# Optimization experiments

Hardware: AMD Instinct MI355X
Metric: run time of the kernel (lower is better)

The kernel has to match this reference:

```python
"""Two-layer hybrid decoder trunk: interleaved forgetting attention (FoX) and multi-head latent attention (MLA).

Each layer uses ONE combined input projection whose columns are split between the layer's
self-mixer head group (3/4 of the width) and a 4-head memory cross-attention group (1/4 of the
width). The two head groups are concatenated and passed through ONE output projection, then a
dense squared-ReLU MLP follows.

Inputs:  x (BATCH, SEQ, D_MODEL) f32, mem (BATCH, 256, D_MODEL) f32, positions (BATCH, SEQ) int32,
         plus all learned parameters (see setup_inputs).
Output:  (BATCH, SEQ, D_MODEL).
"""
import jax, jax.numpy as jnp
from jax import lax

D_MODEL = 4096
BATCH = 4
SEQ = 4096
DEPTH = 2

N_MIXERS = 2
SELF_WIDTH = 3 * D_MODEL // 4
HEAD_DIM = 128
N_SELF_HEADS = SELF_WIDTH // HEAD_DIM
MEM_LEN = 256
N_MEM_HEADS = 4
MEM_HEAD_DIM = (D_MODEL - SELF_WIDTH) // N_MEM_HEADS
MEM_WIDTH = N_MEM_HEADS * MEM_HEAD_DIM
Q_LORA_RANK = 1536
KV_LORA_RANK = 512
QK_NOPE_DIM = 128
QK_ROPE_DIM = 64
V_HEAD_DIM = SELF_WIDTH // N_SELF_HEADS
ROPE_THETA = 10000.0
D_FF = 4 * D_MODEL
Q_BLOCK = 128
NORM_EPS = 1e-6
FOX_IN = 3 * SELF_WIDTH + N_SELF_HEADS + MEM_WIDTH
MLA_IN = Q_LORA_RANK + KV_LORA_RANK + QK_ROPE_DIM + MEM_WIDTH
N_FOX_LAYERS = (DEPTH + N_MIXERS - 1) // N_MIXERS
N_MLA_LAYERS = DEPTH // N_MIXERS


def rms_norm(x, g):
    xf = x.astype(jnp.float32)
    y = xf * lax.rsqrt(jnp.mean(xf * xf, axis=-1, keepdims=True) + NORM_EPS)
    return (y * g.astype(jnp.float32)).astype(x.dtype)


def rope_tables(positions):
    inv_freq = 1.0 / (ROPE_THETA ** (jnp.arange(0, QK_ROPE_DIM, 2, dtype=jnp.float32) / QK_ROPE_DIM))
    ang = positions.astype(jnp.float32)[..., None] * inv_freq
    return jnp.cos(ang)[:, :, None, :], jnp.sin(ang)[:, :, None, :]


def apply_rope(x, cos, sin):
    xf = x.astype(jnp.float32)
    x1, x2 = jnp.split(xf, 2, axis=-1)
    return jnp.concatenate([x1 * cos - x2 * sin, x2 * cos + x1 * sin], axis=-1).astype(x.dtype)


def causal_block_attention(q, k, v, decay_cum=None):
    """Causal softmax attention swept over 128-query blocks.
    q, k: (B, S, H, Dk); v: (B, S, H, Dv); decay_cum: (B, S, H) inclusive cumsum of log forget gates
    (FoX bias logit[t, s] += decay_cum[t] - decay_cum[s]) or None."""
    b, s, h, dk = q.shape
    nb = s // Q_BLOCK
    scale = dk ** -0.5
    q_blocks = jnp.moveaxis(q.reshape(b, nb, Q_BLOCK, h, dk), 1, 0)
    key_pos = jnp.arange(s)
    xs = [jnp.arange(nb), q_blocks]
    if decay_cum is not None:
        key_decay = jnp.transpose(decay_cum, (0, 2, 1))[:, :, None, :]
        xs.append(jnp.moveaxis(decay_cum.reshape(b, nb, Q_BLOCK, h), 1, 0))

    def one_block(args):
        blk, q_blk = args[0], args[1]
        scores = jnp.einsum('bqhd,bkhd->bhqk', q_blk, k).astype(jnp.float32) * scale
        if decay_cum is not None:
            query_decay = jnp.transpose(args[2], (0, 2, 1))[..., None]
            scores = scores + (query_decay - key_decay)
        query_pos = blk * Q_BLOCK + jnp.arange(Q_BLOCK)
        causal = key_pos[None, :] <= query_pos[:, None]
        scores = jnp.where(causal, scores, -jnp.inf)
        probs = jax.nn.softmax(scores, axis=-1).astype(v.dtype)
        return jnp.einsum('bhqk,bkhd->bqhd', probs, v)

    out = lax.map(one_block, tuple(xs))
    return jnp.moveaxis(out, 0, 1).reshape(b, s, h, v.shape[-1])


def memory_branch(q_mem, memq_norm_g, mem_k, mem_v):
    b, s, _ = q_mem.shape
    q = rms_norm(q_mem.reshape(b, s, N_MEM_HEADS, MEM_HEAD_DIM), memq_norm_g)
    scores = jnp.einsum('bqhd,bmhd->bhqm', q, mem_k).astype(jnp.float32) * (MEM_HEAD_DIM ** -0.5)
    probs = jax.nn.softmax(scores, axis=-1).astype(mem_v.dtype)
    return jnp.einsum('bhqm,bmhd->bqhd', probs, mem_v).reshape(b, s, MEM_WIDTH)


def fox_mixer(h, w_in, b_f, q_norm_g, k_norm_g, memq_norm_g, mem_k, mem_v):
    b, s, _ = h.shape
    proj = h @ w_in
    q, k, v, f_logit, q_mem = jnp.split(
        proj, [SELF_WIDTH, 2 * SELF_WIDTH, 3 * SELF_WIDTH, 3 * SELF_WIDTH + N_SELF_HEADS], axis=-1)
    q = rms_norm(q.reshape(b, s, N_SELF_HEADS, HEAD_DIM), q_norm_g)
    k = rms_norm(k.reshape(b, s, N_SELF_HEADS, HEAD_DIM), k_norm_g)
    v = v.reshape(b, s, N_SELF_HEADS, HEAD_DIM)
    log_f = jax.nn.log_sigmoid((f_logit + b_f).astype(jnp.float32))
    decay_cum = jnp.cumsum(log_f, axis=1)
    o_self = causal_block_attention(q, k, v, decay_cum).reshape(b, s, SELF_WIDTH)
    o_mem = memory_branch(q_mem, memq_norm_g, mem_k, mem_v)
    return jnp.concatenate([o_self, o_mem], axis=-1)


def mla_mixer(h, cos, sin, w_in, q_a_norm_g, w_q_b, kv_a_norm_g, w_kv_b, q_norm_g, k_norm_g,
              memq_norm_g, mem_k, mem_v):
    b, s, _ = h.shape
    proj = h @ w_in
    c_q, c_kv, k_rope, q_mem = jnp.split(
        proj, [Q_LORA_RANK, Q_LORA_RANK + KV_LORA_RANK, Q_LORA_RANK + KV_LORA_RANK + QK_ROPE_DIM], axis=-1)
    q = (rms_norm(c_q, q_a_norm_g) @ w_q_b).reshape(b, s, N_SELF_HEADS, QK_NOPE_DIM + QK_ROPE_DIM)
    kv = (rms_norm(c_kv, kv_a_norm_g) @ w_kv_b).reshape(b, s, N_SELF_HEADS, QK_NOPE_DIM + V_HEAD_DIM)
    k_nope, v = jnp.split(kv, [QK_NOPE_DIM], axis=-1)
    k_rope = jnp.broadcast_to(k_rope[:, :, None, :], (b, s, N_SELF_HEADS, QK_ROPE_DIM))
    k = jnp.concatenate([k_nope, k_rope], axis=-1)
    q = rms_norm(q, q_norm_g)
    k = rms_norm(k, k_norm_g)
    q = jnp.concatenate([q[..., :QK_NOPE_DIM], apply_rope(q[..., QK_NOPE_DIM:], cos, sin)], axis=-1)
    k = jnp.concatenate([k[..., :QK_NOPE_DIM], apply_rope(k[..., QK_NOPE_DIM:], cos, sin)], axis=-1)
    o_self = causal_block_attention(q, k, v).reshape(b, s, SELF_WIDTH)
    o_mem = memory_branch(q_mem, memq_norm_g, mem_k, mem_v)
    return jnp.concatenate([o_self, o_mem], axis=-1)


def _dense(key, shape, fan_in):
    return jax.random.normal(key, shape, jnp.float32) * (fan_in ** -0.5)


def _gain(key, shape):
    return 1.0 + 0.02 * jax.random.normal(key, shape, jnp.float32)


def setup_inputs(seed: int = 0) -> dict:
    key = jax.random.key(seed)
    ks = jax.random.split(key, 24)
    nf, nm = N_FOX_LAYERS, N_MLA_LAYERS
    positions = (jax.random.randint(ks[2], (BATCH, 1), 0, 1024, dtype=jnp.int32)
                 + jnp.arange(SEQ, dtype=jnp.int32)[None, :])
    return {
        "x": jax.random.normal(ks[0], (BATCH, SEQ, D_MODEL), jnp.float32),
        "mem": jax.random.normal(ks[1], (BATCH, MEM_LEN, D_MODEL), jnp.float32),
        "positions": positions,
        "mem_norm_g": _gain(ks[3], (D_MODEL,)),
        "w_mem_kv": _dense(ks[4], (D_MODEL, 2 * MEM_WIDTH), D_MODEL),
        "mem_k_norm_g": _gain(ks[5], (MEM_HEAD_DIM,)),
        "attn_norm_g": _gain(ks[6], (DEPTH, D_MODEL)),
        "memq_norm_g": _gain(ks[7], (DEPTH, MEM_HEAD_DIM)),
        "w_o": _dense(ks[8], (DEPTH, D_MODEL, D_MODEL), D_MODEL),
        "mlp_norm_g": _gain(ks[9], (DEPTH, D_MODEL)),
        "w_up": _dense(ks[10], (DEPTH, D_MODEL, D_FF), D_MODEL),
        "w_down": _dense(ks[11], (DEPTH, D_FF, D_MODEL), D_FF),
        "fox_w_in": _dense(ks[12], (nf, D_MODEL, FOX_IN), D_MODEL),
        "fox_b_f": 2.0 + 0.5 * jax.random.normal(ks[13], (nf, N_SELF_HEADS), jnp.float32),
        "fox_q_norm_g": _gain(ks[14], (nf, HEAD_DIM)),
        "fox_k_norm_g": _gain(ks[15], (nf, HEAD_DIM)),
        "mla_w_in": _dense(ks[16], (nm, D_MODEL, MLA_IN), D_MODEL),
        "mla_q_a_norm_g": _gain(ks[17], (nm, Q_LORA_RANK)),
        "mla_w_q_b": _dense(ks[18], (nm, Q_LORA_RANK, N_SELF_HEADS * (QK_NOPE_DIM + QK_ROPE_DIM)), Q_LORA_RANK),
        "mla_kv_a_norm_g": _gain(ks[19], (nm, KV_LORA_RANK)),
        "mla_w_kv_b": _dense(ks[20], (nm, KV_LORA_RANK, N_SELF_HEADS * (QK_NOPE_DIM + V_HEAD_DIM)), KV_LORA_RANK),
        "mla_q_norm_g": _gain(ks[21], (nm, QK_NOPE_DIM + QK_ROPE_DIM)),
        "mla_k_norm_g": _gain(ks[22], (nm, QK_NOPE_DIM + QK_ROPE_DIM)),
    }


def reference(x, mem, positions, mem_norm_g, w_mem_kv, mem_k_norm_g, attn_norm_g, memq_norm_g, w_o,
              mlp_norm_g, w_up, w_down, fox_w_in, fox_b_f, fox_q_norm_g, fox_k_norm_g, mla_w_in,
              mla_q_a_norm_g, mla_w_q_b, mla_kv_a_norm_g, mla_w_kv_b, mla_q_norm_g, mla_k_norm_g):
    b, m, _ = mem.shape
    mem_k, mem_v = jnp.split(rms_norm(mem, mem_norm_g) @ w_mem_kv, 2, axis=-1)
    mem_k = rms_norm(mem_k.reshape(b, m, N_MEM_HEADS, MEM_HEAD_DIM), mem_k_norm_g)
    mem_v = mem_v.reshape(b, m, N_MEM_HEADS, MEM_HEAD_DIM)
    cos, sin = rope_tables(positions)
    for layer in range(DEPTH):
        j = layer // N_MIXERS
        h = rms_norm(x, attn_norm_g[layer])
        if layer % N_MIXERS == 0:
            mixed = fox_mixer(h, fox_w_in[j], fox_b_f[j], fox_q_norm_g[j], fox_k_norm_g[j],
                              memq_norm_g[layer], mem_k, mem_v)
        else:
            mixed = mla_mixer(h, cos, sin, mla_w_in[j], mla_q_a_norm_g[j], mla_w_q_b[j],
                              mla_kv_a_norm_g[j], mla_w_kv_b[j], mla_q_norm_g[j], mla_k_norm_g[j],
                              memq_norm_g[layer], mem_k, mem_v)
        x = x + mixed @ w_o[layer]
        h = rms_norm(x, mlp_norm_g[layer])
        x = x + jnp.square(jax.nn.relu(h @ w_up[layer])) @ w_down[layer]
    return x
```

## Files before the change

### kernel.hip

```cpp
#include <hip/hip_runtime.h>
#include <cstdio>
#include <cstdint>
#include <cstring>

#define LAS __attribute__((address_space(3)))
#define GAS __attribute__((address_space(1)))
typedef unsigned short bf16;
typedef short bf16x8 __attribute__((ext_vector_type(8)));
typedef short s16x4 __attribute__((ext_vector_type(4)));
typedef float f32x2 __attribute__((ext_vector_type(2)));
typedef float f32x4 __attribute__((ext_vector_type(4)));
typedef float f32x8 __attribute__((ext_vector_type(8)));
typedef float f32x16 __attribute__((ext_vector_type(16)));
typedef unsigned u32x4 __attribute__((ext_vector_type(4)));
typedef unsigned u32x2 __attribute__((ext_vector_type(2)));

#ifndef HID_BLK
#define HID_BLK 1
#endif
#ifndef A_BLK
#define A_BLK 1
#endif
constexpr int NB = 4, SEQ = 4096, T = NB * SEQ, DM = 4096, NH = 24, FF = 16384, MLEN = 256, MT = NB * MLEN, NMH = 4;
constexpr int FOX_SRC = 10264, FOXN = 10496;
// ... 134 lines not shown
        if constexpr (ALIGN_EPI) { if (wr == 1) PG8_BAR; }
    }
    PG8_WAIT_V(0);
    if constexpr (!ALIGN_EPI) { if (wr == 0) PG8_BAR; }
    PG8_BAR;
#undef PG8_SA
#undef PG8_SB
#undef PG8_STAGE
#undef PG8_LDA
#undef PG8_LDB
#undef PG8_MMA
#undef PG8_WAIT_V
#undef PG8_WAIT_L
#undef PG8_BAR
#undef PG8_SCHED
}
}
using pg8::Unit;

typedef f32x4 Acc[2][2][4][2];
__device__ __forceinline__ float red_fq(float s) {
    s += __int_as_float(__builtin_amdgcn_ds_swizzle(__float_as_int(s), 0x401F));
    auto rr = __builtin_amdgcn_permlane32_swap(__float_as_uint(s), __float_as_uint(s), false, false);
    return __uint_as_float(rr[0]) + __uint_as_float(rr[1]);
}
__device__ __forceinline__ float ss4(f32x4 a) { return (a[0] * a[0] + a[1] * a[1]) + (a[2] * a[2] + a[3] * a[3]); }
__device__ __forceinline__ u32x4 pack8(f32x4 a, f32x4 b) { u32x4 w; w.x = pg8::cvt_pk_bf16(a[0], a[1]); w.y = pg8::cvt_pk_bf16(a[2], a[3]); w.z = pg8::cvt_pk_bf16(b[0], b[1]); w.w = pg8::cvt_pk_bf16(b[2], b[3]); return w; }
__device__ __forceinline__ f32x4 ld4(const float* p) { return *(const f32x4*)p; }
__device__ __forceinline__ float logsig(float z) { return fminf(z, 0.f) - log1pf(expf(-fabsf(z))); }

struct EpiFoxIn {
    static constexpr bool PERM = true;
    bf16 *Q, *QM; size_t qkv_stride; float *qss, *kss, *mqss, *logf;
    const float *gq, *gk, *gmq, *gmk, *bfg; const LAS float* rtab; int rbase;
    __device__ __forceinline__ void operator()(const Acc& acc, const Unit& u, int wr, int wc, int fr, int fq) const {
        const int pn = u.pn, rowb = u.pm * 256 + wr * 64 + fr, cw = wc * 32 + 8 * fq;
        if (pn < 36) {
            const int sec = pn / 12, hp = pn - sec * 12;
            bf16* base = Q + (size_t)sec * qkv_stride; float* ssb = sec ? kss : qss;
            f32x4 g0 = (f32x4){1.f, 1.f, 1.f, 1.f}, g1 = g0;
            if (sec == 0) { g0 = ld4(gq + cw) * ld4(gk + cw); g1 = ld4(gq + cw + 4) * ld4(gk + cw + 4); }
#pragma unroll
            for (int ai = 0; ai < 2; ++ai)
#pragma unroll
                for (int m = 0; m < 4; ++m) { const int row = rowb + ai * 128 + m * 16; const float rs = rtab[row - rbase];
#pragma unroll
                    for (int bj = 0; bj < 2; ++bj) { const int head = 2 * hp + bj; f32x4 v0 = acc[ai][bj][m][0] * rs, v1 = acc[ai][bj][m][1] * rs;
                        if (sec < 2) { const float s = red_fq(ss4(v0) + ss4(v1)); if (fq == 0) ssb[((size_t)row * NH + head) * 4 + wc] = s; }
                        if (sec == 0) { v0 = v0 * g0; v1 = v1 * g1; }
                        *(u32x4*)(base + ((size_t)head * T + row) * 128 + cw) = pack8(v0, v1); } }
        } else if (pn < 40) {
            const int mh = pn - 36; f32x4 g[2][2];
#pragma unroll
            for (int bj = 0; bj < 2; ++bj) { const int d = 128 * bj + cw; g[bj][0] = ld4(gmq + d) * ld4(gmk + d); g[bj][1] = ld4(gmq + d + 4) * ld4(gmk + d + 4); }
#pragma unroll
            for (int ai = 0; ai < 2; ++ai)
#pragma unroll
                for (int m = 0; m < 4; ++m) { const int row = rowb + ai * 128 + m * 16; const float rs = rtab[row - rbase];
                    f32x4 v[2][2]; float s = 0.f;
#pragma unroll
                    for (int bj = 0; bj < 2; ++bj) { v[bj][0] = acc[ai][bj][m][0] * rs; v[bj][1] = acc[ai][bj][m][1] * rs; s += ss4(v[bj][0]) + ss4(v[bj][1]); }
                    s = red_fq(s); if (fq == 0) mqss[((size_t)row * NMH + mh) * 4 + wc] = s;
#pragma unroll
                    for (int bj = 0; bj < 2; ++bj) *(u32x4*)(QM + ((size_t)mh * T + row) * 256 + 128 * bj + cw) = pack8(v[bj][0] * g[bj][0], v[bj][1] * g[bj][1]); }
        } else {
            if (wc == 0 && fq < 3) {
                const f32x4 b0 = ld4(bfg + 8 * fq), b1 = ld4(bfg + 8 * fq + 4);
#pragma unroll
                for (int ai = 0; ai < 2; ++ai)
#pragma unroll
                    for (int m = 0; m < 4; ++m) { const int row = rowb + ai * 128 + m * 16; const float rs = rtab[row - rbase];
                        const f32x4 v0 = acc[ai][0][m][0] * rs + b0, v1 = acc[ai][0][m][1] * rs + b1;
                        float* lp = logf + ((size_t)(row >> 12) * NH + 8 * fq) * SEQ + (row & (SEQ - 1));
#pragma unroll
                        for (int e = 0; e < 4; ++e) { lp[(size_t)e * SEQ] = logsig(v0[e]); lp[(size_t)(e + 4) * SEQ] = logsig(v1[e]); } }
            }
        }
    }
};
__device__ __forceinline__ void rope8(f32x4& v0, f32x4& v1, const f32x4 g1, const f32x4 g2, const f32x4 cs, const f32x4 sn) {
    const f32x4 x1 = v0 * g1, x2 = v1 * g2; v0 = x1 * cs - x2 * sn; v1 = x2 * cs + x1 * sn;
}
struct EpiMlaIn {
// ... 535 lines not shown
    if (kind == 0) return n;
    if (kind == 1) return n < 9216 ? n : (n < 10240 ? n + 24 : (n < 10264 ? n - 1024 : -1));
    if (kind == 2) return n < 2048 ? n : (n < 3072 ? n + 64 : (n < 3136 ? 2048 + rope_rho(n - 3072) : -1));
    if (kind == 3) { if (n < 3072) return (n >> 7) * 192 + (n & 127); const int m = n - 3072; return (m >> 6) * 192 + 128 + rope_rho(m & 63); }
    { if (n < 3072) return (n >> 7) * 256 + (n & 127); const int m = n - 3072; return (m >> 7) * 256 + 128 + (m & 127); }
}
#define CONV_LOAD(V, it_) do { const int kb_ = (it_) / nblk, nb_ = (it_) - kb_ * nblk; const int sc_ = src4(kind, 32 * nb_ + 4 * g); \
        _Pragma("unroll") for (int i = 0; i < 8; ++i) { const int k_ = 64 * kb_ + 8 * i + kr; \
            V[i] = sc_ >= 0 ? ld4(W + (size_t)k_ * Nsrc + sc_) : (f32x4){0.f, 0.f, 0.f, 0.f}; } } while (0)
#define CONV_EMIT(V, it_) do { const int kb_ = (it_) / nblk, nb_ = (it_) - kb_ * nblk, k0_ = 64 * kb_, n0_ = 32 * nb_; \
        _Pragma("unroll") for (int i = 0; i < 8; ++i) { f32x4 v_ = V[i]; if (gf) v_ = v_ * gf[k0_ + 8 * i + kr]; \
            LAS float* s_ = scr + (8 * i + kr) * 33 + 4 * g; s_[0] = v_[0]; s_[1] = v_[1]; s_[2] = v_[2]; s_[3] = v_[3]; } \
        LDS_WAIT(); asm volatile("" ::: "memory"); \
        _Pragma("unroll") for (int j = 0; j < 4; ++j) { const int n_ = (lane >> 3) + 8 * j; const LAS float* s_ = scr + (8 * c) * 33 + n_; \
            u32x4 o_; o_.x = pg8::cvt_pk_bf16(s_[0 * 33], s_[1 * 33]); o_.y = pg8::cvt_pk_bf16(s_[2 * 33], s_[3 * 33]); o_.z = pg8::cvt_pk_bf16(s_[4 * 33], s_[5 * 33]); o_.w = pg8::cvt_pk_bf16(s_[6 * 33], s_[7 * 33]); \
            *(u32x4*)(WT + (blk ? ((size_t)kb_ * Ndst + (n0_ + n_)) * 64 + 8 * c : (size_t)(n0_ + n_) * K + k0_ + 8 * c)) = o_; } \
        LDS_WAIT(); asm volatile("" ::: "memory"); } while (0)
__device__ __forceinline__ void conv_matrix(const float* W, int K, int Nsrc, int Ndst, int kind, const float* gf, bf16* WT, LAS float* scr, int gw, int NGW, int lane, const int blk = 0) {
    const int nblk = Ndst / 32, nitems = (K / 64) * nblk;
    const int g = lane & 7, kr = lane >> 3, c = lane & 7;
    f32x4 va[8], vb[8];
    int it = gw; if (it >= nitems) return;
    CONV_LOAD(va, it);
    for (;;) {
        const int i1 = it + NGW; if (i1 < nitems) CONV_LOAD(vb, i1);
        CONV_EMIT(va, it);
        if (i1 >= nitems) break;
        const int i2 = i1 + NGW; if (i2 < nitems) CONV_LOAD(va, i2);
        CONV_EMIT(vb, i1);
        if (i2 >= nitems) break;
        it = i2;
    }
}
#undef CONV_LOAD
#undef CONV_EMIT
__device__ __forceinline__ void row_to_bf16_rstd(const float* xrow, bf16* obase, int m, int M, float* rstd, int lane) {
    const f32x4* xr = (const f32x4*)xrow + lane; float s = 0.f; f32x4 v[16];
#pragma unroll
    for (int j = 0; j < 16; ++j) { v[j] = xr[64 * j]; s += ss4(v[j]); }
    s = wave_sum(s);
    if (lane == 0) *rstd = rsqrtf(s * (1.f / DM) + EPS);
#pragma unroll
    for (int j = 0; j < 16; ++j) { u32x2 w; w.x = pg8::cvt_pk_bf16(v[j][0], v[j][1]); w.y = pg8::cvt_pk_bf16(v[j][2], v[j][3]); *(u32x2*)(obase + act_off(m, 256 * j + 4 * lane, M, DM)) = w; }
}
__device__ __forceinline__ void build_rtab(LAS float* tab, const float* src, int np, int rbase, int nrows, float inv_dim, const int wv) {
    int t0 = tid_of(wv); asm volatile("" : "+v"(t0));
    for (int r = t0; r < nrows; r += NWAVES * 64) {
        if (np == 0) { tab[r] = src[rbase + r]; continue; }
        const float* p = src + (size_t)(rbase + r) * np; float s = 0.f;
        for (int i = 0; i < np; i += 4) { const f32x4 v = ld4(p + i); s += (v[0] + v[1]) + (v[2] + v[3]); }
        tab[r] = rsqrtf(s * inv_dim + EPS);
    }
}

struct Args {
    const float *x, *mem; const int* pos; const float *mem_norm_g, *w_mem_kv, *mem_k_norm_g, *attn_norm_g, *memq_norm_g, *w_o, *mlp_norm_g, *w_up, *w_down,
        *fox_w_in, *fox_b_f, *fox_q_norm_g, *fox_k_norm_g, *mla_w_in, *mla_q_a_norm_g, *mla_w_q_b, *mla_kv_a_norm_g, *mla_w_kv_b, *mla_q_norm_g, *mla_k_norm_g;
    float* out; unsigned char* ws;
};
struct ArgsG {
    const GAS float *x, *mem; const GAS int* pos; const GAS float *mem_norm_g, *w_mem_kv, *mem_k_norm_g, *attn_norm_g, *memq_norm_g, *w_o, *mlp_norm_g, *w_up, *w_down,
        *fox_w_in, *fox_b_f, *fox_q_norm_g, *fox_k_norm_g, *mla_w_in, *mla_q_a_norm_g, *mla_w_q_b, *mla_kv_a_norm_g, *mla_w_kv_b, *mla_q_norm_g, *mla_k_norm_g;
    GAS float* out; GAS unsigned char* ws;
};
static_assert(sizeof(ArgsG) == sizeof(Args) && sizeof(Args) == 25 * 8, "argument block");
__device__ __forceinline__ Args to_generic(const ArgsG& g) {
// ... 32 lines not shown
    (void)XB; (void)RSSA; (void)RSSB; (void)COS; (void)SIN; (void)MQSS; (void)QSS; (void)KSS;

    if constexpr ((PHASES >> 0) & 1)
    for (int rep_ = 0; rep_ < REP_P0; ++rep_)
    { PHASE_VARS
        const int vcu = (G % 8 == 0) ? (bx % 8) * (G / 8) + bx / 8 : bx;
        const int gw = vcu * NWAVES + wave, NGW = G * NWAVES;
        LAS float* scr = (LAS float*)(L + wave * 16384);
        conv_matrix(a.fox_w_in, DM, FOX_SRC, FOXN, 1, a.attn_norm_g, (bf16*)(ws + WS_W_FOXIN), scr, gw, NGW, lane, W_BLK);
        if (G != 256) conv_matrix(a.w_o + (size_t)DM * DM, DM, DM, DM, 0, nullptr, (bf16*)(ws + WS_W_O1), scr, gw, NGW, lane, W_BLK);
        conv_matrix(a.w_mem_kv, DM, 2048, 2048, 0, a.mem_norm_g, (bf16*)(ws + WS_W_MEMKV), scr, gw, NGW, lane, W_BLK);
        for (int m = gw; m < T; m += NGW) row_to_bf16_rstd(a.x + (size_t)m * DM, XB, m, T, (float*)(ws + WS_RSTD0) + m, lane);
        for (int m = gw; m < MT; m += NGW) row_to_bf16_rstd(a.mem + (size_t)m * DM, (bf16*)(ws + WS_MEMN), m, MT, (float*)(ws + WS_RSTDM) + m, lane);
        for (int idx = (vcu * NWAVES * 64) + tid; idx < T * 32; idx += G * NWAVES * 64) {
            const int tok = idx >> 5, i = idx & 31;
            const float invf = 1.0f / powf(10000.0f, (float)(2 * i) * (1.0f / 64.0f));
            const float ang = (float)a.pos[tok] * invf; float sn, cs; sincosf(ang, &sn, &cs);
            COS[idx] = cs; SIN[idx] = sn;
        }
    }
    xcd_barrier(bar, wave);

    if constexpr ((PHASES >> 1) & 1)
    for (int rep_ = 0; rep_ < REP_IN; ++rep_)
    { PHASE_VARS if (rep_) __syncthreads();
        build_rtab(TA, (const float*)(ws + WS_RSTD0), 0, rbase, 2048, 0.f, wave);
        build_rtab(TB, (const float*)(ws + WS_RSTDM), 0, 0, MT, 0.f, wave);
        __syncthreads();
        { pg8::Gemm g{(const bf16*)(ws + WS_MEMN), (const bf16*)(ws + WS_W_MEMKV), MT, 2048, DM, W_BLK, A_BLK}; pg8::StaticOrder S; S.init(MT, 2048, G, (bx >= 64 && bx < 96) ? bx - 64 : (1 << 20));
          EpiMemKV E{(bf16*)(ws + WS_MK), (bf16*)(ws + WS_MV), (float*)(ws + WS_MKSS), TB, 0};
          pg8::gemm_phase<EpiMemKV, pg8::StaticOrder, true, true>(L, g, S, E, wave); }
        { pg8::Gemm g{XB, (const bf16*)(ws + WS_W_FOXIN), T, FOXN, DM, W_BLK, A_BLK}; pg8::StaticOrder S; S.init(T, FOXN, G, bx);
          EpiFoxIn E{(bf16*)(ws + WS_FQ), (bf16*)(ws + WS_QM), (WS_FK - WS_FQ) / 2, QSS, KSS, MQSS, (float*)(ws + WS_LOGF),
                     a.fox_q_norm_g, a.fox_k_norm_g, a.memq_norm_g, a.mem_k_norm_g, a.fox_b_f, TA, rbase};
          pg8::gemm_phase<EpiFoxIn, pg8::StaticOrder, true, true>(L, g, S, E, wave); }
        if (G == 256 && bx >= 96) conv_matrix(a.w_up + (size_t)DM * FF, DM, FF, FF, 0, a.mlp_norm_g + DM, (bf16*)(ws + WS_W_UP1), (LAS float*)(L + wave * 16384), (bx - 96) * NWAVES + wave, 160 * NWAVES, lane, W_BLK);
        else if (G != 256) conv_matrix(a.w_up + (size_t)DM * FF, DM, FF, FF, 0, a.mlp_norm_g + DM, (bf16*)(ws + WS_W_UP1), (LAS float*)(L + wave * 16384), bx * NWAVES + wave, G * NWAVES, lane, W_BLK);
    }
    xcd_barrier(bar, wave);

    if constexpr ((PHASES >> 2) & 1)
    for (int rep_ = 0; rep_ < REP_ATT; ++rep_)
    { PHASE_VARS if (rep_) __syncthreads();
        char* al = (char*)lds;
#define P2_CONV() do { const int vcu = (G % 8 == 0) ? (bx % 8) * (G / 8) + bx / 8 : bx; const int gw = vcu * NWAVES + wave, NGW = G * NWAVES; LAS float* scr = (LAS float*)(L + wave * 16384); \
            int lane_c = lane_id(); asm volatile("" : "+v"(lane_c));     \
            __syncthreads(); \
            conv_matrix(a.w_o, DM, DM, DM, 0, nullptr, (bf16*)(ws + WS_W_O0), scr, gw, NGW, lane_c, W_BLK); \
            conv_matrix(a.w_up, DM, FF, FF, 0, a.mlp_norm_g, (bf16*)(ws + WS_W_UP0), scr, gw, NGW, lane_c, W_BLK); \
            conv_matrix(a.w_down, FF, DM, DM, 0, nullptr, (bf16*)(ws + WS_W_DN0), scr, gw, NGW, lane_c, W_BLK); \
            conv_matrix(a.mla_w_in, DM, MLA_SRC, MLAN, 2, a.attn_norm_g + DM, (bf16*)(ws + WS_W_MLAIN), scr, gw, NGW, lane_c, W_BLK); \
            conv_matrix(a.mla_w_q_b, QLR, QBN, QBN, 3, a.mla_q_a_norm_g, (bf16*)(ws + WS_W_QB), scr, gw, NGW, lane_c, W_BLK); \
            conv_matrix(a.mla_w_kv_b, KVLR, KVBN, KVBN, 4, a.mla_kv_a_norm_g, (bf16*)(ws + WS_W_KVB), scr, gw, NGW, lane_c, W_BLK); \
            __syncthreads(); } while (0)
        float skip_th;
        { float gm = 0.f; for (int d = 0; d < 128; d += 4) { const f32x4 g4 = ld4(a.fox_q_norm_g + d) * ld4(a.fox_k_norm_g + d); gm = fmaxf(fmaxf(gm, fmaxf(fabsf(g4[0]), fabsf(g4[1]))), fmaxf(fabsf(g4[2]), fabsf(g4[3]))); }
          skip_th = 34.f * gm + 136.f + 8.f; }
        asm volatile("" : "+v"(skip_th) :: "memory");
        bool conv_done = (rep_ != 0); const int conv_pos = (bx >> 3) & 3;
        if constexpr (ATT_SELF) for (int i = 0;; ++i) {
            if (!conv_done && i == conv_pos) { P2_CONV(); conv_done = true; }
            int Lid = i * G + bx; if (Lid >= 768 * ATT_WRAP) break; Lid = Lid >= 768 ? Lid - 768 : Lid;
            const int xcd = Lid & 7, k = Lid >> 3, bh = xcd * 12 + (k >> 3), x = ((k & 7) + 3 * (k >> 5)) & 7, b = bh / NH, h = bh - b * NH;
            const int nkeys = 256 * (16 - x);
            att::build_decay(al, (const float*)(ws + WS_LOGF) + (size_t)bh * SEQ, nkeys, wave);
            { int tl = tid_of(wave); asm volatile("" : "+v"(tl)); float* RKt = (float*)(al + att::l_rk(128)); const float* kp = KSS + ((size_t)b * SEQ * NH + h) * 4;
              for (int s = tl; s < nkeys; s += NWAVES * 64) { const f32x4 p = ld4(kp + (size_t)s * NH * 4); RKt[s] = rsqrtf(((p[0] + p[1]) + (p[2] + p[3])) * (1.f / 128.f) + EPS) * (0.08838834764831845f * LOG2E); } }
            __syncthreads();
            for (int pass = 0; pass < 2; ++pass) {
                const int qb = pass ? 15 - x : x; const size_t r0 = (size_t)b * SEQ + qb * 256;
                att::Blk B;
                B.Qa = (const bf16*)(ws + WS_FQ) + ((size_t)h * T + r0) * 128; B.Qb = B.Qa;
                B.Ka = (const bf16*)(ws + WS_FK) + ((size_t)h * T + (size_t)b * SEQ) * 128; B.Kb = B.Ka;
                B.V = (const bf16*)(ws + WS_FV) + ((size_t)h * T + (size_t)b * SEQ) * 128;
                B.O = (bf16*)(ws + WS_MIX); B.orow0 = (int)r0; B.ocol0 = h * 128;
                B.qssp = QSS + (r0 * NH + h) * 4;
                B.nkt = 4 * (qb + 1); B.qpos0 = qb * 256;
                { const float* NDLt = (const float*)(al + att::l_dl(128)); const int kt_ = lane_id(); const float ref_ = NDLt[qb * 256];
                  const bool need_ = kt_ < B.nkt && !(ref_ - NDLt[64 * kt_ + 63] > skip_th);
                  const unsigned long long mk_ = __ballot(need_); const int ktmin_ = mk_ ? (int)__builtin_ctzll(mk_) : 0;
                  B.nrun = B.nkt - __builtin_amdgcn_readfirstlane(ktmin_); }
                att::attn_block<128, 128, 4, true, true, true, true, att::Pitch<128, 128, 128, 128, 128, NH * 4>>(al, B, wave);
            }
        }
        if (!conv_done) P2_CONV();
#undef P2_CONV
        if constexpr (ATT_MEM) for (int u_ = bx; u_ < NB * NMH * 16 * ATT_WRAP; u_ += G) { const int u = u_ & 255;
            const int b = u >> 6, mh = (u >> 4) & 3, qb = u & 15; const size_t r0 = (size_t)b * SEQ + qb * 256;
            __syncthreads();
            { int tl = tid_of(wave); asm volatile("" : "+v"(tl)); float* RKt = (float*)(al + att::l_rk(256)); const float* kp = (const float*)(ws + WS_MKSS) + ((size_t)mh * MT + (size_t)b * MLEN) * 4;
              for (int s = tl; s < MLEN; s += NWAVES * 64) { const f32x4 p = ld4(kp + (size_t)s * 4); RKt[s] = rsqrtf(((p[0] + p[1]) + (p[2] + p[3])) * (1.f / 256.f) + EPS) * (0.0625f * LOG2E); } }
            __syncthreads();
            for (int pass = 0; pass < 2; ++pass) {
                att::Blk B;
                B.Qa = (const bf16*)(ws + WS_QM) + ((size_t)mh * T + r0) * 256; B.Qb = B.Qa;
                B.Ka = (const bf16*)(ws + WS_MK) + (size_t)b * MLEN * 1024 + mh * 256; B.Kb = B.Ka;
                B.V = (const bf16*)(ws + WS_MV) + (size_t)b * MLEN * 1024 + mh * 256 + pass * 128;
                B.O = (bf16*)(ws + WS_MIX); B.orow0 = (int)r0; B.ocol0 = 3072 + mh * 256 + pass * 128;
                B.qssp = MQSS + (r0 * NMH + mh) * 4;
                B.nkt = 4; B.nrun = 4; B.qpos0 = 0;
                att::attn_block<256, 256, 4, false, false, false, false, att::Pitch<256, 256, 1024, 1024, 1024, NMH * 4>>(al, B, wave);
            }
        }
    }
    xcd_barrier(bar, wave);

    if constexpr ((PHASES >> 3) & 1)
    for (int rep_ = 0; rep_ < REP_WO; ++rep_)
    { constexpr int REP_X = REP_WO; PHASE_VARS if (rep_) __syncthreads(); pg8::Gemm g{(const bf16*)(ws + WS_MIX), (const bf16*)(ws + WS_W_O0), T, DM, DM, W_BLK, A_BLK}; pg8::StaticOrder S; S.init(T, DM, G, bx);
      EpiRes<false> E{XB, (rep_ + 1 < REP_X) ? (bf16*)(ws + WS_END) : XB, nullptr, RSSA};
      pg8::gemm_phase<EpiRes<false>, pg8::StaticOrder, true, true>(L, g, S, E, wave); }
    xcd_barrier(bar, wave);

    if constexpr ((PHASES >> 4) & 1)
    for (int rep_ = 0; rep_ < REP_UP; ++rep_)
    { PHASE_VARS if (rep_) __syncthreads(); build_rtab(TA, RSSA, 64, rbase, 2048, 1.f / DM, wave); __syncthreads();
      pg8::Gemm g{XB, (const bf16*)(ws + WS_W_UP0), T, FF, DM, W_BLK, A_BLK}; pg8::StaticOrder S; S.init(T, FF, G, bx);
      EpiUp E{(bf16*)(ws + WS_HID), TA, rbase};
      pg8::gemm_phase<EpiUp, pg8::StaticOrder, true, true>(L, g, S, E, wave); }
    xcd_barrier(bar, wave);

    if constexpr ((PHASES >> 5) & 1)
    for (int rep_ = 0; rep_ < REP_DN; ++rep_)
    { constexpr int REP_X = REP_DN; PHASE_VARS if (rep_) __syncthreads(); pg8::Gemm g{(const bf16*)(ws + WS_HID), (const bf16*)(ws + WS_W_DN0), T, DM, FF, W_BLK, HID_BLK}; pg8::StaticOrder S; S.init(T, DM, G, bx);
      EpiRes<false> E{XB, (rep_ + 1 < REP_X) ? (bf16*)(ws + WS_END) : XB, nullptr, RSSB};
      pg8::gemm_phase<EpiRes<false>, pg8::StaticOrder, true, true>(L, g, S, E, wave); }
    xcd_barrier(bar, wave);

    if constexpr ((PHASES >> 6) & 1)
    for (int rep_ = 0; rep_ < REP_IN; ++rep_)
    { PHASE_VARS if (rep_) __syncthreads(); build_rtab(TA, RSSB, 64, rbase, 2048, 1.f / DM, wave); __syncthreads();
      pg8::Gemm g{XB, (const bf16*)(ws + WS_W_MLAIN), T, MLAN, DM, W_BLK, A_BLK}; pg8::StaticOrder S; S.init(T, MLAN, G, bx);
      EpiMlaIn E{(bf16*)(ws + WS_CQ), (bf16*)(ws + WS_CKV), (bf16*)(ws + WS_QM1), (bf16*)(ws + WS_RK), (float*)(ws + WS_CQSS), (float*)(ws + WS_CKVSS), MQSS1, (float*)(ws + WS_KRSS),
                 a.memq_norm_g + 256, a.mem_k_norm_g, a.mla_k_norm_g, COS, SIN, TA, rbase};
      pg8::gemm_phase<EpiMlaIn, pg8::StaticOrder, true, true>(L, g, S, E, wave);
      if (G == 256 && bx >= 64) conv_matrix(a.w_down + (size_t)FF * DM, FF, DM, DM, 0, nullptr, (bf16*)(ws + WS_W_DN1), (LAS float*)(L + wave * 16384), (bx - 64) * NWAVES + wave, 192 * NWAVES, lane, W_BLK);
      else if (G != 256) conv_matrix(a.w_down + (size_t)FF * DM, FF, DM, DM, 0, nullptr, (bf16*)(ws + WS_W_DN1), (LAS float*)(L + wave * 16384), bx * NWAVES + wave, G * NWAVES, lane, W_BLK); }
    xcd_barrier(bar, wave);

    if constexpr ((PHASES >> 7) & 1)
    for (int rep_ = 0; rep_ < REP_IN; ++rep_)
    { PHASE_VARS if (rep_) __syncthreads(); build_rtab(TA, (const float*)(ws + WS_CQSS), 24, rbase, 2048, 1.f / QLR, wave); build_rtab(TB, (const float*)(ws + WS_CKVSS), 8, rbase, 2048, 1.f / KVLR, wave); __syncthreads();
      { pg8::Gemm g{(const bf16*)(ws + WS_CQ), (const bf16*)(ws + WS_W_QB), T, QBN, QLR, W_BLK, A_BLK}; pg8::StaticOrder S; S.init(T, QBN, G, bx);
        EpiQB E{(bf16*)(ws + WS_QN), (bf16*)(ws + WS_QR), QSS1, a.mla_q_norm_g, a.mla_k_norm_g, COS, SIN, TA, rbase};
        pg8::gemm_phase<EpiQB, pg8::StaticOrder, true, true>(L, g, S, E, wave); }
      { pg8::Gemm g{(const bf16*)(ws + WS_CKV), (const bf16*)(ws + WS_W_KVB), T, KVBN, KVLR, W_BLK, A_BLK}; pg8::StaticOrder S; S.init(T, KVBN, G, (bx + 128) % G);
        EpiKVB E{(bf16*)(ws + WS_KN), (bf16*)(ws + WS_VV), KSS1, TB, rbase};
        pg8::gemm_phase<EpiKVB, pg8::StaticOrder, true, true>(L, g, S, E, wave); }
      if (G == 256 && bx >= 128) conv_matrix(a.w_o + (size_t)DM * DM, DM, DM, DM, 0, nullptr, (bf16*)(ws + WS_W_O1), (LAS float*)(L + wave * 16384), (bx - 128) * NWAVES + wave, 128 * NWAVES, lane, W_BLK);
}
    xcd_barrier(bar, wave);

    if constexpr ((PHASES >> 8) & 1)
    for (int rep_ = 0; rep_ < REP_ATT; ++rep_)
    { PHASE_VARS if (rep_) __syncthreads();
        char* al = (char*)lds;
        if constexpr (ATT_SELF) for (int i = 0;; ++i) {
            int Lid = i * G + bx; if (Lid >= 768 * ATT_WRAP) break; Lid = Lid >= 768 ? Lid - 768 : Lid;
            const int xcd = Lid & 7, k = Lid >> 3, bh = xcd * 12 + (k >> 3), x = k & 7, b = bh / NH, h = bh - b * NH;
            const int nkeys = 256 * (16 - x);
            __syncthreads();
            { int tl = tid_of(wave); asm volatile("" : "+v"(tl)); float* RKt = (float*)(al + att::l_rk(192)); const float* kp = KSS1 + ((size_t)b * SEQ * NH + h) * 4; const float* rp = (const float*)(ws + WS_KRSS) + (size_t)b * SEQ * 2;
              for (int s = tl; s < nkeys; s += NWAVES * 64) { const f32x4 p = ld4(kp + (size_t)s * NH * 4); const f32x2 q = *(const f32x2*)(rp + (size_t)s * 2);
                  RKt[s] = rsqrtf((((p[0] + p[1]) + (p[2] + p[3])) + (q[0] + q[1])) * (1.f / 192.f) + EPS) * (0.07216878364870323f * LOG2E); } }
            __syncthreads();
            for (int pass = 0; pass < 2; ++pass) {
                const int qb = pass ? 15 - x : x; const size_t r0 = (size_t)b * SEQ + qb * 256;
                att::Blk B;
                B.Qa = (const bf16*)(ws + WS_QN) + ((size_t)h * T + r0) * 128; B.Qb = (const bf16*)(ws + WS_QR) + ((size_t)h * T + r0) * 64;
                B.Ka = (const bf16*)(ws + WS_KN) + ((size_t)h * T + (size_t)b * SEQ) * 128; B.Kb = (const bf16*)(ws + WS_RK) + (size_t)b * SEQ * 64;
                B.V = (const bf16*)(ws + WS_VV) + ((size_t)h * T + (size_t)b * SEQ) * 128;
                B.O = (bf16*)(ws + WS_MIX1); B.orow0 = (int)r0; B.ocol0 = h * 128;
                B.qssp = QSS1 + (r0 * NH + h) * 8;
                B.nkt = 4 * (qb + 1); B.nrun = B.nkt; B.qpos0 = qb * 256;
                att::attn_block<192, 128, 6, true, false, true, false, att::Pitch<128, 64, 128, 64, 128, NH * 8>>(al, B, wave);
            }
        }
        if constexpr (ATT_MEM) for (int u_ = bx; u_ < NB * NMH * 16 * ATT_WRAP; u_ += G) { const int u = u_ & 255;
            const int b = u >> 6, mh = (u >> 4) & 3, qb = u & 15; const size_t r0 = (size_t)b * SEQ + qb * 256;
            __syncthreads();
            { int tl = tid_of(wave); asm volatile("" : "+v"(tl)); float* RKt = (float*)(al + att::l_rk(256)); const float* kp = (const float*)(ws + WS_MKSS) + ((size_t)mh * MT + (size_t)b * MLEN) * 4;
              for (int s = tl; s < MLEN; s += NWAVES * 64) { const f32x4 p = ld4(kp + (size_t)s * 4); RKt[s] = rsqrtf(((p[0] + p[1]) + (p[2] + p[3])) * (1.f / 256.f) + EPS) * (0.0625f * LOG2E); } }
// ... 62 lines not shown
```

Measured before the change: 10.81 ms.

## Deepen weight-conversion prefetch and move attention-phase conversion to block start/end

Adds a four-deep software-pipelined variant of the fp32-to-bf16 weight conversion routine and uses it for the overlapped conversions of w_up1, w_down1 and w_o1. This keeps more global loads in flight per wave to hide memory latency, at the cost of more registers. It also stops interleaving the layer-0 weight conversion at a per-block position inside the attention loop. Instead, odd blocks convert before attention and even blocks convert after it, which changes the load-balance and overlap pattern between conversion and attention work.

```diff
diff --git a/kernel.hip b/kernel.hip
--- a/kernel.hip
+++ b/kernel.hip
@@ -808,6 +808,25 @@
         it = i2;
     }
 }
+__device__ __forceinline__ void conv_matrix4(const float* W, int K, int Nsrc, int Ndst, int kind, const float* gf, bf16* WT, LAS float* scr, int gw, int NGW, int lane, const int blk = 0) {
+    const int nblk = Ndst / 32, nitems = (K / 64) * nblk;
+    const int g = lane & 7, kr = lane >> 3, c = lane & 7;
+    f32x4 va[8], vb[8], vc[8], vd[8];
+    int i0 = gw; if (i0 >= nitems) return;
+    int i1 = i0 + NGW, i2 = i1 + NGW, i3 = i2 + NGW;
+    CONV_LOAD(va, i0); if (i1 < nitems) CONV_LOAD(vb, i1); if (i2 < nitems) CONV_LOAD(vc, i2);
+    for (;;) {
+        if (i3 < nitems) CONV_LOAD(vd, i3);
+        CONV_EMIT(va, i0); if (i1 >= nitems) break;
+        const int i4 = i3 + NGW; if (i4 < nitems) CONV_LOAD(va, i4);
+        CONV_EMIT(vb, i1); if (i2 >= nitems) break;
+        const int i5 = i4 + NGW; if (i5 < nitems) CONV_LOAD(vb, i5);
+        CONV_EMIT(vc, i2); if (i3 >= nitems) break;
+        const int i6 = i5 + NGW; if (i6 < nitems) CONV_LOAD(vc, i6);
+        CONV_EMIT(vd, i3); if (i4 >= nitems) break;
+        i0 = i4; i1 = i5; i2 = i6; i3 = i6 + NGW;
+    }
+}
 #undef CONV_LOAD
 #undef CONV_EMIT
 __device__ __forceinline__ void row_to_bf16_rstd(const float* xrow, bf16* obase, int m, int M, float* rstd, int lane) {
@@ -908,7 +927,7 @@
           EpiFoxIn E{(bf16*)(ws + WS_FQ), (bf16*)(ws + WS_QM), (WS_FK - WS_FQ) / 2, QSS, KSS, MQSS, (float*)(ws + WS_LOGF),
                      a.fox_q_norm_g, a.fox_k_norm_g, a.memq_norm_g, a.mem_k_norm_g, a.fox_b_f, TA, rbase};
           pg8::gemm_phase<EpiFoxIn, pg8::StaticOrder, true, true>(L, g, S, E, wave); }
-        if (G == 256 && bx >= 96) conv_matrix(a.w_up + (size_t)DM * FF, DM, FF, FF, 0, a.mlp_norm_g + DM, (bf16*)(ws + WS_W_UP1), (LAS float*)(L + wave * 16384), (bx - 96) * NWAVES + wave, 160 * NWAVES, lane, W_BLK);
+        if (G == 256 && bx >= 96) conv_matrix4(a.w_up + (size_t)DM * FF, DM, FF, FF, 0, a.mlp_norm_g + DM, (bf16*)(ws + WS_W_UP1), (LAS float*)(L + wave * 16384), (bx - 96) * NWAVES + wave, 160 * NWAVES, lane, W_BLK);
         else if (G != 256) conv_matrix(a.w_up + (size_t)DM * FF, DM, FF, FF, 0, a.mlp_norm_g + DM, (bf16*)(ws + WS_W_UP1), (LAS float*)(L + wave * 16384), bx * NWAVES + wave, G * NWAVES, lane, W_BLK);
     }
     xcd_barrier(bar, wave);
@@ -918,22 +937,20 @@
     { PHASE_VARS if (rep_) __syncthreads();
         char* al = (char*)lds;
 #define P2_CONV() do { const int vcu = (G % 8 == 0) ? (bx % 8) * (G / 8) + bx / 8 : bx; const int gw = vcu * NWAVES + wave, NGW = G * NWAVES; LAS float* scr = (LAS float*)(L + wave * 16384); \
-            int lane_c = lane_id(); asm volatile("" : "+v"(lane_c));     \
             __syncthreads(); \
-            conv_matrix(a.w_o, DM, DM, DM, 0, nullptr, (bf16*)(ws + WS_W_O0), scr, gw, NGW, lane_c, W_BLK); \
-            conv_matrix(a.w_up, DM, FF, FF, 0, a.mlp_norm_g, (bf16*)(ws + WS_W_UP0), scr, gw, NGW, lane_c, W_BLK); \
-            conv_matrix(a.w_down, FF, DM, DM, 0, nullptr, (bf16*)(ws + WS_W_DN0), scr, gw, NGW, lane_c, W_BLK); \
-            conv_matrix(a.mla_w_in, DM, MLA_SRC, MLAN, 2, a.attn_norm_g + DM, (bf16*)(ws + WS_W_MLAIN), scr, gw, NGW, lane_c, W_BLK); \
-            conv_matrix(a.mla_w_q_b, QLR, QBN, QBN, 3, a.mla_q_a_norm_g, (bf16*)(ws + WS_W_QB), scr, gw, NGW, lane_c, W_BLK); \
-            conv_matrix(a.mla_w_kv_b, KVLR, KVBN, KVBN, 4, a.mla_kv_a_norm_g, (bf16*)(ws + WS_W_KVB), scr, gw, NGW, lane_c, W_BLK); \
+            conv_matrix(a.w_o, DM, DM, DM, 0, nullptr, (bf16*)(ws + WS_W_O0), scr, gw, NGW, lane, W_BLK); \
+            conv_matrix(a.w_up, DM, FF, FF, 0, a.mlp_norm_g, (bf16*)(ws + WS_W_UP0), scr, gw, NGW, lane, W_BLK); \
+            conv_matrix(a.w_down, FF, DM, DM, 0, nullptr, (bf16*)(ws + WS_W_DN0), scr, gw, NGW, lane, W_BLK); \
+            conv_matrix(a.mla_w_in, DM, MLA_SRC, MLAN, 2, a.attn_norm_g + DM, (bf16*)(ws + WS_W_MLAIN), scr, gw, NGW, lane, W_BLK); \
+            conv_matrix(a.mla_w_q_b, QLR, QBN, QBN, 3, a.mla_q_a_norm_g, (bf16*)(ws + WS_W_QB), scr, gw, NGW, lane, W_BLK); \
+            conv_matrix(a.mla_w_kv_b, KVLR, KVBN, KVBN, 4, a.mla_kv_a_norm_g, (bf16*)(ws + WS_W_KVB), scr, gw, NGW, lane, W_BLK); \
             __syncthreads(); } while (0)
+        if (rep_ == 0 && (bx & 1)) P2_CONV();
+        asm volatile("" ::: "memory");
         float skip_th;
         { float gm = 0.f; for (int d = 0; d < 128; d += 4) { const f32x4 g4 = ld4(a.fox_q_norm_g + d) * ld4(a.fox_k_norm_g + d); gm = fmaxf(fmaxf(gm, fmaxf(fabsf(g4[0]), fabsf(g4[1]))), fmaxf(fabsf(g4[2]), fabsf(g4[3]))); }
           skip_th = 34.f * gm + 136.f + 8.f; }
-        asm volatile("" : "+v"(skip_th) :: "memory");
-        bool conv_done = (rep_ != 0); const int conv_pos = (bx >> 3) & 3;
         if constexpr (ATT_SELF) for (int i = 0;; ++i) {
-            if (!conv_done && i == conv_pos) { P2_CONV(); conv_done = true; }
             int Lid = i * G + bx; if (Lid >= 768 * ATT_WRAP) break; Lid = Lid >= 768 ? Lid - 768 : Lid;
             const int xcd = Lid & 7, k = Lid >> 3, bh = xcd * 12 + (k >> 3), x = ((k & 7) + 3 * (k >> 5)) & 7, b = bh / NH, h = bh - b * NH;
             const int nkeys = 256 * (16 - x);
@@ -957,7 +974,7 @@
                 att::attn_block<128, 128, 4, true, true, true, true, att::Pitch<128, 128, 128, 128, 128, NH * 4>>(al, B, wave);
             }
         }
-        if (!conv_done) P2_CONV();
+        if (rep_ == 0 && !(bx & 1)) P2_CONV();
 #undef P2_CONV
         if constexpr (ATT_MEM) for (int u_ = bx; u_ < NB * NMH * 16 * ATT_WRAP; u_ += G) { const int u = u_ & 255;
             const int b = u >> 6, mh = (u >> 4) & 3, qb = u & 15; const size_t r0 = (size_t)b * SEQ + qb * 256;
@@ -1008,7 +1025,7 @@
       EpiMlaIn E{(bf16*)(ws + WS_CQ), (bf16*)(ws + WS_CKV), (bf16*)(ws + WS_QM1), (bf16*)(ws + WS_RK), (float*)(ws + WS_CQSS), (float*)(ws + WS_CKVSS), MQSS1, (float*)(ws + WS_KRSS),
                  a.memq_norm_g + 256, a.mem_k_norm_g, a.mla_k_norm_g, COS, SIN, TA, rbase};
       pg8::gemm_phase<EpiMlaIn, pg8::StaticOrder, true, true>(L, g, S, E, wave);
-      if (G == 256 && bx >= 64) conv_matrix(a.w_down + (size_t)FF * DM, FF, DM, DM, 0, nullptr, (bf16*)(ws + WS_W_DN1), (LAS float*)(L + wave * 16384), (bx - 64) * NWAVES + wave, 192 * NWAVES, lane, W_BLK);
+      if (G == 256 && bx >= 64) conv_matrix4(a.w_down + (size_t)FF * DM, FF, DM, DM, 0, nullptr, (bf16*)(ws + WS_W_DN1), (LAS float*)(L + wave * 16384), (bx - 64) * NWAVES + wave, 192 * NWAVES, lane, W_BLK);
       else if (G != 256) conv_matrix(a.w_down + (size_t)FF * DM, FF, DM, DM, 0, nullptr, (bf16*)(ws + WS_W_DN1), (LAS float*)(L + wave * 16384), bx * NWAVES + wave, G * NWAVES, lane, W_BLK); }
     xcd_barrier(bar, wave);
 
@@ -1021,7 +1038,7 @@
       { pg8::Gemm g{(const bf16*)(ws + WS_CKV), (const bf16*)(ws + WS_W_KVB), T, KVBN, KVLR, W_BLK, A_BLK}; pg8::StaticOrder S; S.init(T, KVBN, G, (bx + 128) % G);
         EpiKVB E{(bf16*)(ws + WS_KN), (bf16*)(ws + WS_VV), KSS1, TB, rbase};
         pg8::gemm_phase<EpiKVB, pg8::StaticOrder, true, true>(L, g, S, E, wave); }
-      if (G == 256 && bx >= 128) conv_matrix(a.w_o + (size_t)DM * DM, DM, DM, DM, 0, nullptr, (bf16*)(ws + WS_W_O1), (LAS float*)(L + wave * 16384), (bx - 128) * NWAVES + wave, 128 * NWAVES, lane, W_BLK);
+      if (G == 256 && bx >= 128) conv_matrix4(a.w_o + (size_t)DM * DM, DM, DM, DM, 0, nullptr, (bf16*)(ws + WS_W_O1), (LAS float*)(L + wave * 16384), (bx - 128) * NWAVES + wave, 128 * NWAVES, lane, W_BLK);
 }
     xcd_barrier(bar, wave);
 
```

Result: no change. 10.78 ms (-0.2%).

## Stage FoX sum-of-squares in LDS for coalesced stores and reschedule weight conversion

Applied to the files above, without the earlier changes.

In the FoX input-projection epilogue, per-row sum-of-squares partials are first written to a shared-memory scratch area. After a barrier they are stored to global memory as contiguous f32x4 vectors, replacing scattered scalar stores. Separately, the weight-conversion work in the attention phase now runs before the self-attention loop on odd blocks and after it on even blocks, instead of at a staggered iteration inside the loop. This adds a block barrier to the epilogue and relies on the LDS region at that offset being free during the epilogue.

```diff
diff --git a/kernel.hip b/kernel.hip
--- a/kernel.hip
+++ b/kernel.hip
@@ -190,7 +190,7 @@
 struct EpiFoxIn {
     static constexpr bool PERM = true;
     bf16 *Q, *QM; size_t qkv_stride; float *qss, *kss, *mqss, *logf;
-    const float *gq, *gk, *gmq, *gmk, *bfg; const LAS float* rtab; int rbase;
+    const float *gq, *gk, *gmq, *gmk, *bfg; const LAS float* rtab; int rbase; LAS float* red;
     __device__ __forceinline__ void operator()(const Acc& acc, const Unit& u, int wr, int wc, int fr, int fq) const {
         const int pn = u.pn, rowb = u.pm * 256 + wr * 64 + fr, cw = wc * 32 + 8 * fq;
         if (pn < 36) {
@@ -204,9 +204,14 @@
                 for (int m = 0; m < 4; ++m) { const int row = rowb + ai * 128 + m * 16; const float rs = rtab[row - rbase];
 #pragma unroll
                     for (int bj = 0; bj < 2; ++bj) { const int head = 2 * hp + bj; f32x4 v0 = acc[ai][bj][m][0] * rs, v1 = acc[ai][bj][m][1] * rs;
-                        if (sec < 2) { const float s = red_fq(ss4(v0) + ss4(v1)); if (fq == 0) ssb[((size_t)row * NH + head) * 4 + wc] = s; }
+                        if (sec < 2) { const float s = red_fq(ss4(v0) + ss4(v1)); if (fq == 0) red[(((row & 255) * 2 + bj) << 2) + wc] = s; }
                         if (sec == 0) { v0 = v0 * g0; v1 = v1 * g1; }
                         *(u32x4*)(base + ((size_t)head * T + row) * 128 + cw) = pack8(v0, v1); } }
+            if (sec < 2) {
+                asm volatile("s_waitcnt lgkmcnt(0)" ::: "memory"); __builtin_amdgcn_s_barrier(); asm volatile("" ::: "memory");
+                const int t_ = ((wr * 4 + wc) << 6) | (fq << 4) | fr, rl = t_ >> 1, bjt = t_ & 1;
+                const f32x4 v = *(const LAS f32x4*)(red + ((rl * 2 + bjt) << 2));
+                *(f32x4*)(ssb + ((size_t)(u.pm * 256 + rl) * NH + 2 * hp + bjt) * 4) = v; }
         } else if (pn < 40) {
             const int mh = pn - 36; f32x4 g[2][2];
 #pragma unroll
@@ -906,7 +911,7 @@
           pg8::gemm_phase<EpiMemKV, pg8::StaticOrder, true, true>(L, g, S, E, wave); }
         { pg8::Gemm g{XB, (const bf16*)(ws + WS_W_FOXIN), T, FOXN, DM, W_BLK, A_BLK}; pg8::StaticOrder S; S.init(T, FOXN, G, bx);
           EpiFoxIn E{(bf16*)(ws + WS_FQ), (bf16*)(ws + WS_QM), (WS_FK - WS_FQ) / 2, QSS, KSS, MQSS, (float*)(ws + WS_LOGF),
-                     a.fox_q_norm_g, a.fox_k_norm_g, a.memq_norm_g, a.mem_k_norm_g, a.fox_b_f, TA, rbase};
+                     a.fox_q_norm_g, a.fox_k_norm_g, a.memq_norm_g, a.mem_k_norm_g, a.fox_b_f, TA, rbase, (LAS float*)(L + 151552)};
           pg8::gemm_phase<EpiFoxIn, pg8::StaticOrder, true, true>(L, g, S, E, wave); }
         if (G == 256 && bx >= 96) conv_matrix(a.w_up + (size_t)DM * FF, DM, FF, FF, 0, a.mlp_norm_g + DM, (bf16*)(ws + WS_W_UP1), (LAS float*)(L + wave * 16384), (bx - 96) * NWAVES + wave, 160 * NWAVES, lane, W_BLK);
         else if (G != 256) conv_matrix(a.w_up + (size_t)DM * FF, DM, FF, FF, 0, a.mlp_norm_g + DM, (bf16*)(ws + WS_W_UP1), (LAS float*)(L + wave * 16384), bx * NWAVES + wave, G * NWAVES, lane, W_BLK);
@@ -918,22 +923,20 @@
     { PHASE_VARS if (rep_) __syncthreads();
         char* al = (char*)lds;
 #define P2_CONV() do { const int vcu = (G % 8 == 0) ? (bx % 8) * (G / 8) + bx / 8 : bx; const int gw = vcu * NWAVES + wave, NGW = G * NWAVES; LAS float* scr = (LAS float*)(L + wave * 16384); \
-            int lane_c = lane_id(); asm volatile("" : "+v"(lane_c));     \
             __syncthreads(); \
-            conv_matrix(a.w_o, DM, DM, DM, 0, nullptr, (bf16*)(ws + WS_W_O0), scr, gw, NGW, lane_c, W_BLK); \
-            conv_matrix(a.w_up, DM, FF, FF, 0, a.mlp_norm_g, (bf16*)(ws + WS_W_UP0), scr, gw, NGW, lane_c, W_BLK); \
-            conv_matrix(a.w_down, FF, DM, DM, 0, nullptr, (bf16*)(ws + WS_W_DN0), scr, gw, NGW, lane_c, W_BLK); \
-            conv_matrix(a.mla_w_in, DM, MLA_SRC, MLAN, 2, a.attn_norm_g + DM, (bf16*)(ws + WS_W_MLAIN), scr, gw, NGW, lane_c, W_BLK); \
-            conv_matrix(a.mla_w_q_b, QLR, QBN, QBN, 3, a.mla_q_a_norm_g, (bf16*)(ws + WS_W_QB), scr, gw, NGW, lane_c, W_BLK); \
-            conv_matrix(a.mla_w_kv_b, KVLR, KVBN, KVBN, 4, a.mla_kv_a_norm_g, (bf16*)(ws + WS_W_KVB), scr, gw, NGW, lane_c, W_BLK); \
+            conv_matrix(a.w_o, DM, DM, DM, 0, nullptr, (bf16*)(ws + WS_W_O0), scr, gw, NGW, lane, W_BLK); \
+            conv_matrix(a.w_up, DM, FF, FF, 0, a.mlp_norm_g, (bf16*)(ws + WS_W_UP0), scr, gw, NGW, lane, W_BLK); \
+            conv_matrix(a.w_down, FF, DM, DM, 0, nullptr, (bf16*)(ws + WS_W_DN0), scr, gw, NGW, lane, W_BLK); \
+            conv_matrix(a.mla_w_in, DM, MLA_SRC, MLAN, 2, a.attn_norm_g + DM, (bf16*)(ws + WS_W_MLAIN), scr, gw, NGW, lane, W_BLK); \
+            conv_matrix(a.mla_w_q_b, QLR, QBN, QBN, 3, a.mla_q_a_norm_g, (bf16*)(ws + WS_W_QB), scr, gw, NGW, lane, W_BLK); \
+            conv_matrix(a.mla_w_kv_b, KVLR, KVBN, KVBN, 4, a.mla_kv_a_norm_g, (bf16*)(ws + WS_W_KVB), scr, gw, NGW, lane, W_BLK); \
             __syncthreads(); } while (0)
+        if (rep_ == 0 && (bx & 1)) P2_CONV();
+        asm volatile("" ::: "memory");
         float skip_th;
         { float gm = 0.f; for (int d = 0; d < 128; d += 4) { const f32x4 g4 = ld4(a.fox_q_norm_g + d) * ld4(a.fox_k_norm_g + d); gm = fmaxf(fmaxf(gm, fmaxf(fabsf(g4[0]), fabsf(g4[1]))), fmaxf(fabsf(g4[2]), fabsf(g4[3]))); }
           skip_th = 34.f * gm + 136.f + 8.f; }
-        asm volatile("" : "+v"(skip_th) :: "memory");
-        bool conv_done = (rep_ != 0); const int conv_pos = (bx >> 3) & 3;
         if constexpr (ATT_SELF) for (int i = 0;; ++i) {
-            if (!conv_done && i == conv_pos) { P2_CONV(); conv_done = true; }
             int Lid = i * G + bx; if (Lid >= 768 * ATT_WRAP) break; Lid = Lid >= 768 ? Lid - 768 : Lid;
             const int xcd = Lid & 7, k = Lid >> 3, bh = xcd * 12 + (k >> 3), x = ((k & 7) + 3 * (k >> 5)) & 7, b = bh / NH, h = bh - b * NH;
             const int nkeys = 256 * (16 - x);
@@ -957,7 +960,7 @@
                 att::attn_block<128, 128, 4, true, true, true, true, att::Pitch<128, 128, 128, 128, 128, NH * 4>>(al, B, wave);
             }
         }
-        if (!conv_done) P2_CONV();
+        if (rep_ == 0 && !(bx & 1)) P2_CONV();
 #undef P2_CONV
         if constexpr (ATT_MEM) for (int u_ = bx; u_ < NB * NMH * 16 * ATT_WRAP; u_ += G) { const int u = u_ & 255;
             const int b = u >> 6, mh = (u >> 4) & 3, qb = u & 15; const size_t r0 = (size_t)b * SEQ + qb * 256;
```

After: 10.76 ms. Within noise of the previous version (-0.4%).
